# Kernel tuning notes

Measured on AMD Instinct MI355X. Metric: run time of the kernel, lower is better.

The kernel has to match this reference:

```python
import math
import jax, jax.numpy as jnp
from jax import lax

D_MODEL = 2048
BATCH = 16
SEQ = 2048
DEPTH = 2

CHUNK = 64
Q_BLOCK = 128
NORM_EPS = 1e-6
D_FF = ((8 * D_MODEL // 3 + 127) // 128) * 128

RET_WIDTH = D_MODEL // 2
RET_HEADS = 4
RET_HEAD_DIM = RET_WIDTH // RET_HEADS
RET_THETA = 10000.0

SSM_WIDTH = D_MODEL - RET_WIDTH
SSM_GROUP = 16
SSM_GROUPS = SSM_WIDTH // SSM_GROUP
SSM_STATE = 64
DT_MIN = 1e-3
DT_MAX = 1e-1

DIFF_HEAD_DIM = 128
DIFF_HEADS = D_MODEL // (2 * DIFF_HEAD_DIM)
ROPE_THETA = 500000.0
ROPE_FRAC = 4

N_EVEN = (DEPTH + 1) // 2
N_ODD = DEPTH // 2


def rms_norm(x, g):
    xf = x.astype(jnp.float32)
    y = xf * lax.rsqrt(jnp.mean(xf * xf, axis=-1, keepdims=True) + NORM_EPS)
    return (y * g.astype(jnp.float32)).astype(x.dtype)


def head_rms(x):
    xf = x.astype(jnp.float32)
    return (xf * lax.rsqrt(jnp.mean(xf * xf, axis=-1, keepdims=True) + NORM_EPS)).astype(x.dtype)


def swiglu(x, w_gate, w_up, w_down):
    return (jax.nn.silu(x @ w_gate) * (x @ w_up)) @ w_down


def rope_tables(seq, rot_dim, theta):
    inv = 1.0 / (theta ** (jnp.arange(0, rot_dim, 2, dtype=jnp.float32) / rot_dim))
    ang = jnp.arange(seq, dtype=jnp.float32)[:, None] * inv[None, :]
    return jnp.cos(ang), jnp.sin(ang)


def apply_rotary(x, cos, sin):
    half = cos.shape[-1]
    c = cos[:, None, :].astype(x.dtype)
    s = sin[:, None, :].astype(x.dtype)
    x1 = x[..., :half]
    x2 = x[..., half:2 * half]
    return jnp.concatenate([x1 * c - x2 * s, x2 * c + x1 * s, x[..., 2 * half:]], axis=-1)


def retention(q, k, v):
    b, s, h, d = q.shape
    nc = s // CHUNK
    dt = q.dtype
    log_g = jnp.log(1.0 - 2.0 ** (-5.0 - jnp.arange(h, dtype=jnp.float32)))
    idx = jnp.arange(CHUNK, dtype=jnp.float32)
    intra_decay = jnp.exp(log_g[:, None, None] * jnp.abs(idx[:, None] - idx[None, :])).astype(dt)
    q_decay = jnp.exp(log_g[None, :] * (idx[:, None] + 1.0)).astype(dt)[None, :, :, None]
    k_decay = jnp.exp(log_g[None, :] * (CHUNK - 1.0 - idx[:, None])).astype(dt)[None, :, :, None]
    chunk_decay = jnp.exp(log_g * CHUNK).astype(dt)[None, :, None, None]
    k = k * (d ** -0.5)
    qc = q.reshape(b, nc, CHUNK, h, d)
    kc = k.reshape(b, nc, CHUNK, h, d)
    vc = v.reshape(b, nc, CHUNK, h, d)
    scores = jnp.einsum('bnihd,bnjhd->bnhij', qc, kc) * intra_decay
    intra = jnp.einsum('bnhij,bnjhd->bnihd', scores, vc)

    def step(state, xs):
        q_i, k_i, v_i = xs
        inter = jnp.einsum('bihd,bhde->bihe', q_i * q_decay, state)
        state = state * chunk_decay + jnp.einsum('bjhd,bjhe->bhde', k_i * k_decay, v_i)
        return state, inter

    xs = (jnp.moveaxis(qc, 1, 0), jnp.moveaxis(kc, 1, 0), jnp.moveaxis(vc, 1, 0))
    _, inter = lax.scan(step, jnp.zeros((b, h, d, d), dt), xs)
    out = intra + jnp.moveaxis(inter, 0, 1)
    return out.reshape(b, s, h, d)


def s5_block(u, lam_re, lam_im, log_step, b_re, b_im, c_re, c_im, d_skip, w_glu, b_glu):
    bsz, s, _ = u.shape
    dt = u.dtype
    ug = u.reshape(bsz, s, SSM_GROUPS, SSM_GROUP)
    f32 = jnp.float32
    step = jnp.exp(log_step.astype(f32))[:, None]
    lr = lam_re.astype(f32)
    li = lam_im.astype(f32)
    mag = jnp.exp(lr * step)
    a_re = mag * jnp.cos(li * step)
    a_im = mag * jnp.sin(li * step)
    den = lr * lr + li * li
    nr = a_re - 1.0
    f_re = (nr * lr + a_im * li) / den
    f_im = (a_im * lr - nr * li) / den
    br = b_re.astype(f32)
    bi = b_im.astype(f32)
    bb_re = (f_re[..., None] * br - f_im[..., None] * bi).astype(dt)
    bb_im = (f_re[..., None] * bi + f_im[..., None] * br).astype(dt)
    x_re = jnp.einsum('bsgp,gnp->bsgn', ug, bb_re)
    x_im = jnp.einsum('bsgp,gnp->bsgn', ug, bb_im)
    shape = (1, s, SSM_GROUPS, SSM_STATE)
    a_re_s = jnp.broadcast_to(a_re.astype(dt)[None, None], shape)
    a_im_s = jnp.broadcast_to(a_im.astype(dt)[None, None], shape)

    def combine(left, right):
        ar1, ai1, br1, bi1 = left
        ar2, ai2, br2, bi2 = right
        return (ar1 * ar2 - ai1 * ai2,
                ar1 * ai2 + ai1 * ar2,
                ar2 * br1 - ai2 * bi1 + br2,
                ar2 * bi1 + ai2 * br1 + bi2)

    _, _, h_re, h_im = lax.associative_scan(combine, (a_re_s, a_im_s, x_re, x_im), axis=1)
    y = (jnp.einsum('bsgn,gpn->bsgp', h_re, c_re) - jnp.einsum('bsgn,gpn->bsgp', h_im, c_im))
    y = y.reshape(bsz, s, SSM_WIDTH) + d_skip * u
    z = jax.nn.gelu(y)
    return z * jax.nn.sigmoid(z @ w_glu + b_glu)


def retention_s5_mixer(h, w_in, w_out, lam_re, lam_im, log_step, b_re, b_im, c_re, c_im,
                       d_skip, w_glu, b_glu, ret_cos, ret_sin):
    b, s, _ = h.shape
    proj = h @ w_in
    q, k, v, g, u = jnp.split(proj, [RET_WIDTH, 2 * RET_WIDTH, 3 * RET_WIDTH, 4 * RET_WIDTH], axis=-1)
    q = apply_rotary(q.reshape(b, s, RET_HEADS, RET_HEAD_DIM), ret_cos, ret_sin)
    k = apply_rotary(k.reshape(b, s, RET_HEADS, RET_HEAD_DIM), ret_cos, ret_sin)
    v = v.reshape(b, s, RET_HEADS, RET_HEAD_DIM)
    y_a = head_rms(retention(q, k, v)).reshape(b, s, RET_WIDTH) * jax.nn.silu(g)
    y_b = s5_block(u, lam_re, lam_im, log_step, b_re, b_im, c_re, c_im, d_skip, w_glu, b_glu)
    return jnp.concatenate([y_a, y_b], axis=-1) @ w_out


def diff_attention(h, w_qkv, w_out, lq1, lk1, lq2, lk2, subln, cos, sin, lambda_init):
    b, s, _ = h.shape
    q, k, v = jnp.split(h @ w_qkv, 3, axis=-1)
    q = apply_rotary(q.reshape(b, s, 2 * DIFF_HEADS, DIFF_HEAD_DIM), cos, sin)
    k = apply_rotary(k.reshape(b, s, 2 * DIFF_HEADS, DIFF_HEAD_DIM), cos, sin)
    q = q.reshape(b, s, DIFF_HEADS, 2, DIFF_HEAD_DIM)
    k = k.reshape(b, s, DIFF_HEADS, 2, DIFF_HEAD_DIM)
    v = v.reshape(b, s, DIFF_HEADS, 2 * DIFF_HEAD_DIM)
    f32 = jnp.float32
    lam = (jnp.exp(jnp.sum(lq1.astype(f32) * lk1.astype(f32)))
           - jnp.exp(jnp.sum(lq2.astype(f32) * lk2.astype(f32))) + lambda_init)
    scale = DIFF_HEAD_DIM ** -0.5
    neg = jnp.finfo(f32).min
    outs = []
    for blk in range(s // Q_BLOCK):
        q0 = blk * Q_BLOCK
        kv_end = q0 + Q_BLOCK
        qb = q[:, q0:kv_end]
        kb = k[:, :kv_end]
        vb = v[:, :kv_end]
        sc = jnp.einsum('bqhcd,bkhcd->bhcqk', qb, kb).astype(f32) * scale
        q_chunk = jnp.arange(q0, kv_end) // CHUNK
        k_chunk = jnp.arange(kv_end) // CHUNK
        sc = jnp.where(q_chunk[:, None] >= k_chunk[None, :], sc, neg)
        p = jax.nn.softmax(sc, axis=-1)
        attn = p[:, :, 0] - lam * p[:, :, 1]
        outs.append(jnp.einsum('bhqk,bkhe->bqhe', attn.astype(v.dtype), vb))
    o = jnp.concatenate(outs, axis=1)
    o = rms_norm(o, subln) * (1.0 - lambda_init)
    return o.reshape(b, s, D_MODEL) @ w_out


def setup_inputs(seed: int = 0) -> dict:
    key = jax.random.key(seed)
    ks = jax.random.split(key, 32)
    f32 = jnp.float32
    D = D_MODEL

    def nrm(k, shape, scale):
        return jax.random.normal(k, shape, f32) * scale

    n_idx = jnp.arange(SSM_STATE, dtype=f32)
    return {
        "x": jax.random.normal(ks[0], (BATCH, SEQ, D), f32),
        "ffn_norm": 1.0 + nrm(ks[1], (DEPTH, 2, D), 0.01),
        "ffn_w_gate": nrm(ks[2], (DEPTH, 2, D, D_FF), D ** -0.5),
        "ffn_w_up": nrm(ks[3], (DEPTH, 2, D, D_FF), D ** -0.5),
        "ffn_w_down": nrm(ks[4], (DEPTH, 2, D_FF, D), D_FF ** -0.5),
        "mix_norm": 1.0 + nrm(ks[5], (DEPTH, D), 0.01),
        "ab_w_in": nrm(ks[6], (N_EVEN, D, 4 * RET_WIDTH + SSM_WIDTH), D ** -0.5),
        "ab_w_out": nrm(ks[7], (N_EVEN, RET_WIDTH + SSM_WIDTH, D), (RET_WIDTH + SSM_WIDTH) ** -0.5),
        "ssm_lambda_re": -0.5 + nrm(ks[8], (N_EVEN, SSM_GROUPS, SSM_STATE), 0.01),
        "ssm_lambda_im": math.pi * n_idx + nrm(ks[9], (N_EVEN, SSM_GROUPS, SSM_STATE), 0.01),
        "ssm_log_step": jax.random.uniform(ks[10], (N_EVEN, SSM_GROUPS), f32,
                                           math.log(DT_MIN), math.log(DT_MAX)),
        "ssm_b_re": nrm(ks[11], (N_EVEN, SSM_GROUPS, SSM_STATE, SSM_GROUP), (2 * SSM_GROUP) ** -0.5),
        "ssm_b_im": nrm(ks[12], (N_EVEN, SSM_GROUPS, SSM_STATE, SSM_GROUP), (2 * SSM_GROUP) ** -0.5),
        "ssm_c_re": nrm(ks[13], (N_EVEN, SSM_GROUPS, SSM_GROUP, SSM_STATE), SSM_STATE ** -0.5),
        "ssm_c_im": nrm(ks[14], (N_EVEN, SSM_GROUPS, SSM_GROUP, SSM_STATE), SSM_STATE ** -0.5),
        "ssm_d": nrm(ks[15], (N_EVEN, SSM_WIDTH), 1.0),
        "ssm_w_glu": nrm(ks[16], (N_EVEN, SSM_WIDTH, SSM_WIDTH), SSM_WIDTH ** -0.5),
        "ssm_b_glu": nrm(ks[17], (N_EVEN, SSM_WIDTH), 0.01),
        "c_w_qkv": nrm(ks[18], (N_ODD, D, 3 * D), D ** -0.5),
        "c_w_out": nrm(ks[19], (N_ODD, D, D), D ** -0.5),
        "c_lambda_q1": nrm(ks[20], (N_ODD, DIFF_HEAD_DIM), 0.1),
        "c_lambda_k1": nrm(ks[21], (N_ODD, DIFF_HEAD_DIM), 0.1),
        "c_lambda_q2": nrm(ks[22], (N_ODD, DIFF_HEAD_DIM), 0.1),
        "c_lambda_k2": nrm(ks[23], (N_ODD, DIFF_HEAD_DIM), 0.1),
        "c_subln": 1.0 + nrm(ks[24], (N_ODD, 2 * DIFF_HEAD_DIM), 0.01),
        "final_norm": 1.0 + nrm(ks[25], (D,), 0.01),
    }


def reference(x, ffn_norm, ffn_w_gate, ffn_w_up, ffn_w_down, mix_norm, ab_w_in, ab_w_out,
              ssm_lambda_re, ssm_lambda_im, ssm_log_step, ssm_b_re, ssm_b_im, ssm_c_re, ssm_c_im,
# ... rest of the reference not shown
```

## Files before the change

kernel.hip:

```cpp
#include <hip/hip_runtime.h>
#include <hip/hip_cooperative_groups.h>
#include <cstdio>
#include <cstdint>
namespace cg = cooperative_groups;

#define LAS __attribute__((address_space(3)))
typedef unsigned short bf16_t;
typedef unsigned long long u64_t;
constexpr float SSQ_FIX = 16777216.0f, SSQ_INV = 1.0f / 16777216.0f;
typedef short bf16x8 __attribute__((ext_vector_type(8)));
typedef short s16x4 __attribute__((ext_vector_type(4)));
typedef float f32x4 __attribute__((ext_vector_type(4)));
typedef float f32x2 __attribute__((ext_vector_type(2)));
typedef float f32x16 __attribute__((ext_vector_type(16)));
typedef unsigned u32x4 __attribute__((ext_vector_type(4)));
typedef unsigned u32x2 __attribute__((ext_vector_type(2)));

#ifndef MK_PER_PHASE
#define MK_PER_PHASE 0
#endif

constexpr int TT = 32768, SEQ = 2048, DM = 2048, DFF = 5504, NGU = 2 * DFF;
constexpr int PW = 5120, QW = 6144;
constexpr float EPS = 1e-6f;
// ... 372 lines not shown
        const f32x4* xr = (const f32x4*)(in + (size_t)row * DM) + lane;
        f32x4 v[8]; float ss = 0.f;
#pragma unroll
        for (int j = 0; j < 8; ++j) { v[j] = xr[64 * j]; ss += (v[j][0] * v[j][0] + v[j][1] * v[j][1]) + (v[j][2] * v[j][2] + v[j][3] * v[j][3]); }
        const float rs = 1.0f / sqrtf(wave_sum(ss) * (1.0f / DM) + EPS);
#pragma unroll
        for (int j = 0; j < 8; ++j) {
            const f32x4 y = v[j] * rs * gv[j];
            if constexpr (TO_BF16) { u32x2 w; w.x = pk2(y[0], y[1]); w.y = pk2(y[2], y[3]); *((u32x2*)(outb + (size_t)row * DM) + lane + 64 * j) = w; }
            else { *((f32x4*)(outf + (size_t)row * DM) + lane + 64 * j) = y; }
        }
    }
}

__device__ __forceinline__ void cast_phase(const float* in, bf16_t* outb, u64_t* ssq, int gw, int NGW, int lane) {
    for (int row = gw; row < TT; row += NGW) {
        const f32x4* xr = (const f32x4*)(in + (size_t)row * DM) + lane;
        f32x4 v[8]; float ss = 0.f;
#pragma unroll
        for (int j = 0; j < 8; ++j) { v[j] = xr[64 * j]; ss += (v[j][0] * v[j][0] + v[j][1] * v[j][1]) + (v[j][2] * v[j][2] + v[j][3] * v[j][3]); }
        ss = wave_sum(ss);
        if (lane == 0) ssq[row] = (u64_t)(ss * SSQ_FIX);
#pragma unroll
        for (int j = 0; j < 8; ++j) { u32x2 w; w.x = pk2(v[j][0], v[j][1]); w.y = pk2(v[j][2], v[j][3]); *((u32x2*)(outb + (size_t)row * DM) + lane + 64 * j) = w; }
    }
}

__device__ __forceinline__ void final_phase(const bf16_t* xb, const u64_t* ssq, const float* __restrict__ g, float* outf, int gw, int NGW, int lane) {
    f32x4 gv[4][2];
#pragma unroll
    for (int j = 0; j < 4; ++j) { gv[j][0] = *(const f32x4*)(g + 8 * (lane + 64 * j)); gv[j][1] = *(const f32x4*)(g + 8 * (lane + 64 * j) + 4); }
    for (int row = gw; row < TT; row += NGW) {
        const float rs = __builtin_amdgcn_rsqf((float)ssq[row] * SSQ_INV * (1.0f / DM) + EPS);
        const u32x4* xr = (const u32x4*)(xb + (size_t)row * DM) + lane;
        u32x4 v[4];
#pragma unroll
        for (int j = 0; j < 4; ++j) v[j] = xr[64 * j];
#pragma unroll
        for (int j = 0; j < 4; ++j) {
            float* op = outf + (size_t)row * DM + 8 * (lane + 64 * j);
            *(f32x4*)op = (f32x4){bflo(v[j].x), bfhi(v[j].x), bflo(v[j].y), bfhi(v[j].y)} * rs * gv[j][0];
            *(f32x4*)(op + 4) = (f32x4){bflo(v[j].z), bfhi(v[j].z), bflo(v[j].w), bfhi(v[j].w)} * rs * gv[j][1];
        }
    }
}

__device__ __forceinline__ void tables_phase(unsigned char* ws, const float* const* in_unused, const float* lam_re, const float* lam_im, const float* log_step, const float* b_re, const float* b_im,
                                             const float* lq1, const float* lk1, const float* lq2, const float* lk2, int gtid, int NT_) {
    float* rcos = (float*)(ws + WS_RCOS); float* rsin = (float*)(ws + WS_RSIN); float* acos_ = (float*)(ws + WS_ACOS); float* asin_ = (float*)(ws + WS_ASIN);
    float* s5a = (float*)(ws + WS_S5A); float* s5bb = (float*)(ws + WS_S5BB);
    for (int i = gtid; i < SEQ * 128; i += NT_) {
        const int pos = i >> 7, f = i & 127;
        const float inv = (float)exp2(-((double)(2 * f) / 256.0) * 13.287712379549449);
        const float ang = (float)pos * inv; double s, c; sincos_d((double)ang, s, c); rcos[i] = (float)c; rsin[i] = (float)s;
    }
    for (int i = gtid; i < SEQ * 16; i += NT_) {
        const int pos = i >> 4, f = i & 15;
        const float inv = (float)exp2(-((double)(2 * f) / 32.0) * 18.931568569324174);
        const float ang = (float)pos * inv; double s, c; sincos_d((double)ang, s, c); acos_[i] = (float)c; asin_[i] = (float)s;
    }
    for (int i = gtid; i < 64 * 64; i += NT_) {
        const int g = i >> 6;
        const double step = exp((double)log_step[g]), lr = (double)lam_re[i], li = (double)lam_im[i];
        const double mag = exp(lr * step); double s, c; sincos_d(li * step, s, c);
        const double are = mag * c, aim = mag * s, den = lr * lr + li * li, nr = are - 1.0;
        const double fre = (nr * lr + aim * li) / den, fim = (aim * lr - nr * li) / den;
        s5a[2 * i] = (float)are; s5a[2 * i + 1] = (float)aim;
        for (int p = 0; p < 16; ++p) { const double br = (double)b_re[i * 16 + p], bi = (double)b_im[i * 16 + p];
            s5bb[(size_t)i * 32 + p] = (float)(fre * br - fim * bi); s5bb[(size_t)i * 32 + 16 + p] = (float)(fre * bi + fim * br); }
    }
    if (gtid == 0) { float s1 = 0.f, s2 = 0.f; for (int i = 0; i < 128; ++i) { s1 += lq1[i] * lk1[i]; s2 += lq2[i] * lk2[i]; }
        ((float*)(ws + WS_CTL))[0] = expf(s1) - expf(s2) + LAMBDA_INIT; }
}

__device__ __forceinline__ void s5_phase(LAS unsigned char* lds, const unsigned char* ws, const bf16_t* proj, const float* c_re, const float* c_im, const float* dskip, bf16_t* z,
                                         int vcu, int G, int wave, int lane) {
    const float* s5a = (const float*)(ws + WS_S5A); const float* s5bb = (const float*)(ws + WS_S5BB);
    LAS bf16_t* Hc = (LAS bf16_t*)(lds + wave * 8704);
    const int fr = lane & 15, fq = lane >> 4;
    for (int seq = vcu * 8 + wave; seq < 1024; seq += G * 8) {
        const int b = seq >> 6, g = seq & 63, n = lane;
        float bbre[16], bbim[16];
#pragma unroll
        for (int p = 0; p < 16; ++p) { bbre[p] = s5bb[(size_t)(g * 64 + n) * 32 + p]; bbim[p] = s5bb[(size_t)(g * 64 + n) * 32 + 16 + p]; }
        const float are = s5a[2 * (g * 64 + n)], aim = s5a[2 * (g * 64 + n) + 1];
        bf16x8 cf[4];
#pragma unroll
        for (int ks = 0; ks < 4; ++ks) { u32x4 w; unsigned* wp = (unsigned*)&w;
#pragma unroll
            for (int j2 = 0; j2 < 4; ++j2) { float v[2];
#pragma unroll
                for (int e = 0; e < 2; ++e) { const int k = 32 * ks + 8 * fq + 2 * j2 + e; v[e] = (k < 64) ? c_re[(size_t)(g * 16 + fr) * 64 + k] : -c_im[(size_t)(g * 16 + fr) * 64 + (k - 64)]; }
                wp[j2] = pk2(v[0], v[1]); }
            cf[ks] = __builtin_bit_cast(bf16x8, w); }
        const float dsk = dskip[g * 16 + fr];
        float hre = 0.f, him = 0.f;
        for (int ch = 0; ch < SEQ / 32; ++ch) {
            const size_t row0 = (size_t)b * SEQ + ch * 32;
            const bf16_t* up = proj + (row0 + (lane & 31)) * PW + 4096 + g * 16;
            const u32x4 ua = *(const u32x4*)up, ub = *(const u32x4*)(up + 8);
            float uf[16];
            uf[0] = bflo(ua.x); uf[1] = bfhi(ua.x); uf[2] = bflo(ua.y); uf[3] = bfhi(ua.y); uf[4] = bflo(ua.z); uf[5] = bfhi(ua.z); uf[6] = bflo(ua.w); uf[7] = bfhi(ua.w);
            uf[8] = bflo(ub.x); uf[9] = bfhi(ub.x); uf[10] = bflo(ub.y); uf[11] = bfhi(ub.y); uf[12] = bflo(ub.z); uf[13] = bfhi(ub.z); uf[14] = bflo(ub.w); uf[15] = bfhi(ub.w);
#pragma unroll
            for (int k = 0; k < 32; ++k) {
                f32x2 xx = (f32x2){0.f, 0.f};
#pragma unroll
                for (int p = 0; p < 16; ++p) { const float su = __builtin_bit_cast(float, __builtin_amdgcn_readlane(__builtin_bit_cast(int, uf[p]), k));
                    xx = __builtin_elementwise_fma((f32x2){su, su}, (f32x2){bbre[p], bbim[p]}, xx); }
                const float nr = are * hre - aim * him + xx[0], ni = are * him + aim * hre + xx[1]; hre = nr; him = ni;
                Hc[k * 136 + n] = (bf16_t)f2bf(hre); Hc[k * 136 + 64 + n] = (bf16_t)f2bf(him);
            }
#pragma unroll
            for (int sb = 0; sb < 2; ++sb) {
                f32x4 y = (f32x4){0.f, 0.f, 0.f, 0.f};
#pragma unroll
                for (int ks = 0; ks < 4; ++ks) { const bf16x8 hf = *(const LAS bf16x8*)(Hc + (16 * sb + fr) * 136 + 32 * ks + 8 * fq); y = __builtin_amdgcn_mfma_f32_16x16x32_bf16(hf, cf[ks], y, 0, 0, 0); }
#pragma unroll
                for (int i = 0; i < 4; ++i) { const size_t row = row0 + 16 * sb + 4 * fq + i;
                    const float uu = bf2f(proj[row * PW + 4096 + g * 16 + fr]); const float yy = y[i] + dsk * uu;
                    z[row * 1024 + g * 16 + fr] = (bf16_t)f2bf(gelu_tanh_f(yy)); }
            }
        }
    }
}

#define MF32(a, b, c) __builtin_amdgcn_mfma_f32_32x32x16_bf16((a), (b), (c), 0, 0, 0)
#define AT_WAITV(n) asm volatile("s_waitcnt vmcnt(" #n ")" ::: "memory")
#define AT_BAR() asm volatile("s_waitcnt lgkmcnt(0)\n\ts_barrier" ::: "memory")
__device__ __forceinline__ s16x4 vtr(const LAS unsigned char* p) { typedef short v4i16_t __attribute__((ext_vector_type(4))); return __builtin_bit_cast(s16x4, __builtin_amdgcn_ds_read_tr16_b64_v4i16((LAS v4i16_t*)p)); }
__device__ __forceinline__ int crow(int i, int h) { return (i & 3) + 8 * (i >> 2) + 4 * h; }

template <int MODE>
__device__ __forceinline__ void attn_unit(LAS unsigned char* lds, const bf16_t* src, const int pitch, const int kcol, const int vcol, const int b, const int h, const int ub,
                                          bf16_t* outp, const bf16_t* gsrc, const float* subln, const float lam) {
    constexpr int NKS = MODE ? 8 : 16, NDB = 4, ROWS = MODE ? 64 : 128;
    const int tid = threadIdx.x, lane = tid & 63, r = lane & 31, hh = lane >> 5;
    const int wid = __builtin_amdgcn_readfirstlane(tid >> 6);
    const int rg = MODE ? (wid & 1) : (wid & 3), vh = MODE ? ((wid >> 1) & 1) : (wid >> 2), cc = MODE ? (wid >> 2) : 0;
    const size_t rowbase = (size_t)b * SEQ; const int q0 = ub * ROWS, NT = MODE ? (ub + 1) : (2 * ub + 2);
    const int qrow = q0 + rg * 32 + r;
    AT_WAITV(0);
#define AT_ISSUE(t, buf) do { const bf16_t* gk_ = src + (rowbase + (size_t)(t) * 64) * pitch; int rv_ = r; asm volatile("" : "+v"(rv_)); \
        _Pragma("unroll") for (int i_ = 0; i_ < 4; ++i_) { const int c_ = wid * 4 + i_; const int row_ = c_ * 2 + hh; \
            const unsigned ok_ = (unsigned)(row_ * pitch + kcol + ((rv_ ^ (row_ & 15)) << 3)); \
            __builtin_amdgcn_global_load_lds((const unsigned*)(gk_ + ok_), (LAS unsigned*)(lds + (buf) * 65536 + c_ * 1024), 16, 0, 0); \
            const unsigned ov_ = (unsigned)(row_ * pitch + vcol + ((rv_ ^ ((row_ & 3) << 2)) << 3)); \
            __builtin_amdgcn_global_load_lds((const unsigned*)(gk_ + ov_), (LAS unsigned*)(lds + (buf) * 65536 + 32768 + c_ * 1024), 16, 0, 0); } } while (0)
    AT_ISSUE(0, 0);
    bf16x8 qf[NKS];
    { const bf16_t* qp = src + (rowbase + qrow) * pitch + h * 256 + cc * 128 + 8 * hh;
#pragma unroll
      for (int d0 = 0; d0 < NKS; ++d0) qf[d0] = *(const bf16x8*)(qp + 16 * d0); }
    f32x16 O[NDB];
#pragma unroll
    for (int db = 0; db < NDB; ++db)
#pragma unroll
        for (int i = 0; i < 16; ++i) O[db][i] = 0.f;
    float mrun = 0.f, lrun = 0.f;
    const float lgam = __builtin_log2f(1.0f - __builtin_amdgcn_exp2f(-5.0f - (float)h));
    const int r15 = r & 15;
    const int kunit0 = cc * 16;
    const int q4 = (lane & 15) >> 2, p4 = lane & 3, blk16 = (lane >> 4) & 1;
    const int vlane = (4 * hh + q4) * 512 + ((2 * blk16 + (p4 >> 1)) << 4) + 8 * (p4 & 1);
    for (int t = 0; t < NT; ++t) {
        if (t + 1 < NT) { AT_ISSUE(t + 1, (t + 1) & 1); AT_WAITV(8); } else { AT_WAITV(0); }
        AT_BAR();
        const bool active = MODE ? true : !(t == NT - 1 && rg < 2);
        if (active) {
            const LAS unsigned char* Kb = lds + (t & 1) * 65536; const LAS unsigned char* Vb = Kb + 32768;
            int r15v = r15 ^ hh ^ kunit0, q4v = q4 << 2; asm volatile("" : "+v"(r15v), "+v"(q4v));
            bf16x8 pf[4];
            if constexpr (MODE) {
                f32x16 p0, p1;
#pragma unroll
                for (int i = 0; i < 16; ++i) { p0[i] = -mrun; p1[i] = -mrun; }
                { const LAS unsigned char* kr0 = Kb + r * 512; const LAS unsigned char* kr1 = Kb + (32 + r) * 512;
#pragma unroll
                  for (int d0 = 0; d0 < NKS; ++d0) { const int uo = ((2 * d0) ^ r15v) << 4;
                      const bf16x8 k0 = *(const LAS bf16x8*)(kr0 + uo); const bf16x8 k1 = *(const LAS bf16x8*)(kr1 + uo);
                      p0 = MF32(k0, qf[d0], p0); p1 = MF32(k1, qf[d0], p1);
                      if ((d0 & 3) == 3) __builtin_amdgcn_sched_barrier(0); } }
                float rm = p0[0];
#pragma unroll
                for (int i = 0; i < 16; ++i) { rm = fmaxf(rm, p0[i]); rm = fmaxf(rm, p1[i]); }
                rm = fmaxf(rm, __shfl_xor(rm, 32));
                if (t == 0 || __any(rm > 8.0f)) {
                    const float dl = (t == 0) ? rm : fmaxf(rm, 0.f); const float al = (t == 0) ? 1.0f : __builtin_amdgcn_exp2f(-dl); lrun *= al; mrun += dl;
#pragma unroll
                    for (int i = 0; i < 16; ++i) { p0[i] -= dl; p1[i] -= dl; }
#pragma unroll
                    for (int db = 0; db < NDB; ++db) O[db] = O[db] * al;
                }
                float sum = 0.f;
#pragma unroll
                for (int i = 0; i < 16; ++i) { p0[i] = __builtin_amdgcn_exp2f(p0[i]); p1[i] = __builtin_amdgcn_exp2f(p1[i]); sum += p0[i] + p1[i]; }
                lrun += sum;
                u32x4 w;
                w.x = cvt_pk_bf16(p0[0], p0[1]); w.y = cvt_pk_bf16(p0[2], p0[3]); w.z = cvt_pk_bf16(p0[4], p0[5]); w.w = cvt_pk_bf16(p0[6], p0[7]); pf[0] = __builtin_bit_cast(bf16x8, w);
                w.x = cvt_pk_bf16(p0[8], p0[9]); w.y = cvt_pk_bf16(p0[10], p0[11]); w.z = cvt_pk_bf16(p0[12], p0[13]); w.w = cvt_pk_bf16(p0[14], p0[15]); pf[1] = __builtin_bit_cast(bf16x8, w);
                w.x = cvt_pk_bf16(p1[0], p1[1]); w.y = cvt_pk_bf16(p1[2], p1[3]); w.z = cvt_pk_bf16(p1[4], p1[5]); w.w = cvt_pk_bf16(p1[6], p1[7]); pf[2] = __builtin_bit_cast(bf16x8, w);
                w.x = cvt_pk_bf16(p1[8], p1[9]); w.y = cvt_pk_bf16(p1[10], p1[11]); w.z = cvt_pk_bf16(p1[12], p1[13]); w.w = cvt_pk_bf16(p1[14], p1[15]); pf[3] = __builtin_bit_cast(bf16x8, w);
            } else {
#pragma unroll
                for (int blk = 0; blk < 2; ++blk) {
                    f32x16 p;
#pragma unroll
                    for (int i = 0; i < 16; ++i) p[i] = 0.f;
                    const LAS unsigned char* kr = Kb + (32 * blk + r) * 512;
#pragma unroll
                    for (int d0 = 0; d0 < NKS; ++d0) { const int uo = ((2 * d0) ^ r15v) << 4;
                        const bf16x8 k0 = *(const LAS bf16x8*)(kr + uo); p = MF32(k0, qf[d0], p);
                        if ((d0 & 3) == 3) __builtin_amdgcn_sched_barrier(0); }
                    const int kb = t * 64 + 32 * blk + 4 * hh;
#pragma unroll
                    for (int i = 0; i < 16; ++i) { const int kv = kb + (i & 3) + 8 * (i >> 2);
                        p[i] *= __builtin_amdgcn_exp2f(lgam * fabsf((float)(qrow - kv)) - 4.0f); }
                    u32x4 w;
                    w.x = cvt_pk_bf16(p[0], p[1]); w.y = cvt_pk_bf16(p[2], p[3]); w.z = cvt_pk_bf16(p[4], p[5]); w.w = cvt_pk_bf16(p[6], p[7]); pf[2 * blk] = __builtin_bit_cast(bf16x8, w);
                    w.x = cvt_pk_bf16(p[8], p[9]); w.y = cvt_pk_bf16(p[10], p[11]); w.z = cvt_pk_bf16(p[12], p[13]); w.w = cvt_pk_bf16(p[14], p[15]); pf[2 * blk + 1] = __builtin_bit_cast(bf16x8, w);
                    __builtin_amdgcn_sched_barrier(0);
                }
            }
            const LAS unsigned char* vb = Vb + vlane;
            __builtin_amdgcn_sched_barrier(0);
#pragma unroll
            for (int db = 0; db < NDB; ++db) {
                const int dunit = vh * 16 + 4 * db;
                const LAS unsigned char* vp = vb + ((dunit ^ q4v) << 4);
#pragma unroll
                for (int ks = 0; ks < 4; ++ks) {
                    const int kvb = 32 * (ks >> 1) + 16 * (ks & 1);
                    const s16x4 lo = vtr(vp + kvb * 512), hi = vtr(vp + (kvb + 8) * 512);
                    const bf16x8 vf = __builtin_shufflevector(lo, hi, 0, 1, 2, 3, 4, 5, 6, 7);
                    O[db] = MF32(vf, pf[ks], O[db]);
                }
                __builtin_amdgcn_sched_barrier(0);
            }
        }
        AT_BAR();
    }
    const size_t orow = rowbase + qrow;
    LAS float* SS = (LAS float*)(lds + 131072);
    if constexpr (MODE) {
        const float l = lrun + __shfl_xor(lrun, 32); const float inv = 1.0f / l;
        LAS float* X = (LAS float*)(lds + (wid & 3) * 16384);
        if (cc == 1) {
#pragma unroll
            for (int db = 0; db < NDB; ++db)
#pragma unroll
                for (int i = 0; i < 16; ++i) X[(db * 16 + i) * 64 + lane] = O[db][i] * inv;
        }
        AT_BAR();
        float ss = 0.f;
        if (cc == 0) {
#pragma unroll
            for (int db = 0; db < NDB; ++db)
#pragma unroll
                for (int i = 0; i < 16; ++i) { const float o = O[db][i] * inv - lam * X[(db * 16 + i) * 64 + lane]; O[db][i] = o; ss += o * o; }
        }
        ss += __shfl_xor(ss, 32);
        if (hh == 0) SS[wid * 32 + r] = ss;
        AT_BAR();
        if (cc == 0) {
            ss += SS[(wid ^ 2) * 32 + r];
            const float rs = (1.0f - LAMBDA_INIT) / sqrtf(ss * (1.0f / 256.0f) + EPS);
            bf16_t* op = outp + orow * DM + h * 256 + vh * 128 + 4 * hh;
            const float* slp = subln + vh * 128 + 4 * hh;
#pragma unroll
            for (int db = 0; db < NDB; ++db)
#pragma unroll
                for (int i4 = 0; i4 < 4; ++i4) { const int d = 32 * db + 8 * i4;
                    const f32x4 sl = *(const f32x4*)(slp + d);
                    u32x2 w; w.x = cvt_pk_bf16(O[db][4 * i4] * rs * sl[0], O[db][4 * i4 + 1] * rs * sl[1]); w.y = cvt_pk_bf16(O[db][4 * i4 + 2] * rs * sl[2], O[db][4 * i4 + 3] * rs * sl[3]);
                    *(u32x2*)(op + d) = w; }
        }
        AT_BAR();
    } else {
        float ss = 0.f;
#pragma unroll
        for (int db = 0; db < NDB; ++db)
#pragma unroll
            for (int i = 0; i < 16; ++i) ss += O[db][i] * O[db][i];
        ss += __shfl_xor(ss, 32);
        if (hh == 0) SS[wid * 32 + r] = ss;
        AT_BAR();
        ss += SS[(wid ^ 4) * 32 + r];
        const float rs = 1.0f / sqrtf(ss * (1.0f / 256.0f) + EPS);
        const bf16_t* gp = gsrc + orow * PW + 3072 + h * 256 + vh * 128 + 4 * hh;
        bf16_t* op = outp + orow * DM + h * 256 + vh * 128 + 4 * hh;
#pragma unroll
        for (int db = 0; db < NDB; ++db)
#pragma unroll
            for (int i4 = 0; i4 < 4; ++i4) { const int d = 32 * db + 8 * i4;
                const u32x2 gg = *(const u32x2*)(gp + d);
                u32x2 w; w.x = cvt_pk_bf16(O[db][4 * i4] * rs * silu_f(bflo(gg.x)), O[db][4 * i4 + 1] * rs * silu_f(bfhi(gg.x)));
                w.y = cvt_pk_bf16(O[db][4 * i4 + 2] * rs * silu_f(bflo(gg.y)), O[db][4 * i4 + 3] * rs * silu_f(bfhi(gg.y)));
                *(u32x2*)(op + d) = w; }
        AT_BAR();
    }
#undef AT_ISSUE
}

template <int MODE>
__device__ __forceinline__ void attn_phase(LAS unsigned char* lds, const bf16_t* src, int pitch, int kcol0, int vcol0, int nheads, bf16_t* outp, const bf16_t* gsrc, const float* subln, float lam, int vcu, int G) {
    constexpr int NU = MODE ? 32 : 16;
    const int npairs = 16 * nheads * (NU / 2);
    for (int pr = vcu; pr < npairs; pr += G) {
        const int bh = pr / (NU / 2), p = pr % (NU / 2), b = bh / nheads, h = bh % nheads;
        attn_unit<MODE>(lds, src, pitch, kcol0 + h * 256, vcol0 + h * 256, b, h, NU - 1 - p, outp, gsrc, subln, lam);
        attn_unit<MODE>(lds, src, pitch, kcol0 + h * 256, vcol0 + h * 256, b, h, p, outp, gsrc, subln, lam);
    }
}

#define XB_TMO      128
#define XB_XCNT(j)  (256  + 64 * (j))
#define XB_XSUB(j)  (1280 + 64 * (j))
#define XB_XGEN(j)  (2304 + 64 * (j))
#define XB_TOP      3328
#define XB_TOPGEN   3392
#define XCD_BAR_WORDS 3456
#define XB_SPIN_CAP (1u << 18)
__device__ __forceinline__ unsigned xb_ld(unsigned* p)              { return __hip_atomic_load(p, __ATOMIC_RELAXED, __HIP_MEMORY_SCOPE_AGENT); }
__device__ __forceinline__ unsigned xb_add(unsigned* p, unsigned v) { return __hip_atomic_fetch_add(p, v, __ATOMIC_RELAXED, __HIP_MEMORY_SCOPE_AGENT); }
__device__ __forceinline__ unsigned xb_xcc_id() { return (unsigned)__builtin_amdgcn_s_getreg((3 << 11) | 20) & 0xFu; }
#define XB_SPIN(cond, bar) do { unsigned _sp = 0; while (cond) { __builtin_amdgcn_s_sleep(1); \
    if ((++_sp & 255u) == 0u) { if (xb_ld(&(bar)[XB_TMO])) break; if (_sp > XB_SPIN_CAP) { atomicAdd(&(bar)[XB_TMO], 1u); break; } } } } while (0)
struct XcdBarrier { unsigned* bar; unsigned x; volatile LAS unsigned* st; };
__device__ __forceinline__ XcdBarrier xcd_barrier_post(unsigned* bar, volatile LAS unsigned* st) {
    XcdBarrier b; b.bar = bar; b.x = xb_xcc_id(); b.st = st;
    if (threadIdx.x == 0) (void)xb_add(&bar[XB_XCNT(b.x)], 1u);
    return b;
}
__device__ __forceinline__ void xcd_barrier_complete(unsigned* bar, unsigned x, unsigned& nloc, unsigned& nx) {
    const unsigned G = gridDim.x * gridDim.y * gridDim.z;
    unsigned sum, cnt, mine, sp = 0u;
    for (;;) {
        sum = 0u; cnt = 0u; mine = 0u;
#pragma unroll
        for (unsigned j = 0; j < 16; ++j) { const unsigned c = xb_ld(&bar[XB_XCNT(j)]); sum += c; cnt += (c > 0u) ? 1u : 0u; mine = (j == x) ? c : mine; }
        if (sum == G) break;
        __builtin_amdgcn_s_sleep(1);
        if ((++sp & 255u) == 0u) { if (xb_ld(&bar[XB_TMO])) break; if (sp > XB_SPIN_CAP) { atomicAdd(&bar[XB_TMO], 1u); break; } }
    }
    nloc = mine > 0u ? mine : 1u; nx = cnt > 0u ? cnt : 1u;
}
__device__ __forceinline__ void xcd_barrier(const XcdBarrier& b) {
    asm volatile("s_waitcnt vmcnt(0)" ::: "memory");
    __syncthreads();
    if (threadIdx.x == 0) {
        unsigned* bar = b.bar;
        __builtin_amdgcn_s_waitcnt(0);
        unsigned nloc = b.st[0], nx = b.st[1];
        if (nloc == 0u) { xcd_barrier_complete(bar, b.x, nloc, nx); b.st[0] = nloc; b.st[1] = nx; }
        const unsigned old = xb_add(&bar[XB_XSUB(b.x)], 1u);
        const unsigned gen = old / nloc;
        if (old + 1u == (gen + 1u) * nloc) {
            __builtin_amdgcn_fence(__ATOMIC_RELEASE, "agent");
            asm volatile("s_waitcnt vmcnt(0)" ::: "memory");
            const unsigned og = xb_add(&bar[XB_TOP], 1u);
            const unsigned tg = og / nx;
            if (og + 1u == (tg + 1u) * nx) xb_add(&bar[XB_TOPGEN], 1u);
            else XB_SPIN(xb_ld(&bar[XB_TOPGEN]) == tg, bar);
            __builtin_amdgcn_fence(__ATOMIC_ACQUIRE, "agent");
            xb_add(&bar[XB_XGEN(b.x)], 1u);
            asm volatile("s_waitcnt vmcnt(0)" ::: "memory");
        } else {
            XB_SPIN(xb_ld(&bar[XB_XGEN(b.x)]) == gen, bar);
            __builtin_amdgcn_fence(__ATOMIC_ACQUIRE, "agent");
            asm volatile("s_waitcnt vmcnt(0)" ::: "memory");
        }
    }
    __syncthreads();
}

struct Params { const float* in[26]; float* out; unsigned char* ws; int lo, hi; };
constexpr int NPHASE = 17;

__global__ void __launch_bounds__(512) fwd_megakernel(Params P) {
    extern __shared__ __attribute__((aligned(16))) unsigned char lds_raw[];
    LAS unsigned char* lds = (LAS unsigned char*)lds_raw;
    const int tid = threadIdx.x, lane = tid & 63, wave = __builtin_amdgcn_readfirstlane(tid >> 6);
    const int G = gridDim.x, bx = blockIdx.x;
    const int vcu = (G % 8 == 0) ? (bx % 8) * (G / 8) + bx / 8 : bx;
    const int gw = vcu * 8 + wave, NGW = G * 8;
    unsigned char* ws = P.ws;
    float* out = P.out;
    bf16_t* Wgu = (bf16_t*)(ws + WS_WGU); bf16_t* Wd = (bf16_t*)(ws + WS_WD); bf16_t* Win = (bf16_t*)(ws + WS_WIN); bf16_t* Wout = (bf16_t*)(ws + WS_WOUT);
    bf16_t* Wglu = (bf16_t*)(ws + WS_WGLU); bf16_t* Wqkv = (bf16_t*)(ws + WS_WQKV); bf16_t* Wco = (bf16_t*)(ws + WS_WCO);
    bf16_t* XN = (bf16_t*)(ws + WS_XN); bf16_t* BIG = (bf16_t*)(ws + WS_BIG); bf16_t* ZB = (bf16_t*)(ws + WS_Z);
    const float* x = P.in[0]; const float* ffn_norm = P.in[1]; const float* mix_norm = P.in[5];
#if MK_PER_PHASE
#define SYNC(k) do { } while (0)
#else
    cg::grid_group grid = cg::this_grid();
    { volatile LAS unsigned* st0 = (volatile LAS unsigned*)(lds + 139264); if (tid < 2) st0[tid] = 0u; }
    __syncthreads();
    const XcdBarrier xbar = xcd_barrier_post((unsigned*)(ws + WS_BAR), (volatile LAS unsigned*)(lds + 139264));
#define SYNC(k) do { if (P.lo <= (k) && (k) + 1 < P.hi) { if ((k) == 0) grid.sync(); else xcd_barrier(xbar); } } while (0)
#endif
#ifndef DUPMASK
#define DUPMASK 0u
#endif
#define IN(k) (P.lo <= (k) && (k) < P.hi)
#define REP(k) for (int rep_ = 0; rep_ < (((DUPMASK >> (k)) & 1u) ? 2 : 1); ++rep_)

    u64_t* SSQ = (u64_t*)(ws + WS_SSQ);
    bf16_t* YC = (bf16_t*)(ws + WS_YC);
    const float* rcos = (const float*)(ws + WS_RCOS); const float* rsin = (const float*)(ws + WS_RSIN);
    const float* acos_ = (const float*)(ws + WS_ACOS); const float* asin_ = (const float*)(ws + WS_ASIN);
    if (IN(0)) REP(0) {
        LAS float* scr = (LAS float*)(lds + wave * 16640);
        const size_t gsz = (size_t)DM * DFF;
#pragma unroll 1
        for (int i = 0; i < 4; ++i) {
            conv_matrix(P.in[2] + i * gsz, Wgu + (size_t)i * NGU * DM, DM, DFF, 1, ffn_norm + i * DM, scr, gw, NGW, lane);
            conv_matrix(P.in[3] + i * gsz, Wgu + (size_t)i * NGU * DM, DM, DFF, 2, ffn_norm + i * DM, scr, gw, NGW, lane);
            conv_matrix(P.in[4] + i * gsz, Wd + (size_t)i * DM * DFF, DFF, DM, 0, nullptr, scr, gw, NGW, lane);
        }
        conv_matrix(P.in[6], Win, DM, PW, 0, mix_norm, scr, gw, NGW, lane);
        conv_matrix(P.in[7], Wout, DM, DM, 0, nullptr, scr, gw, NGW, lane);
        conv_matrix(P.in[16], Wglu, 1024, 1024, 0, nullptr, scr, gw, NGW, lane);
        conv_matrix(P.in[18], Wqkv, DM, QW, 0, mix_norm + DM, scr, gw, NGW, lane);
        conv_matrix(P.in[19], Wco, DM, DM, 0, nullptr, scr, gw, NGW, lane);
        tables_phase(ws, nullptr, P.in[8], P.in[9], P.in[10], P.in[11], P.in[12], P.in[20], P.in[21], P.in[22], P.in[23], vcu * 512 + tid, G * 512);
        for (int i = vcu * 512 + tid; i < 6 * TT; i += G * 512) SSQ[TT + i] = 0ull;
        cast_phase(x, XN, SSQ, gw, NGW, lane);
    }
    SYNC(0);
#if !MK_PER_PHASE
    if ((DUPMASK >> 20) & 1u) { for (int q_ = 0; q_ < 32; ++q_) grid.sync(); }
#endif
    if (IN(1)) { run_gemm(lds, XN, Wgu, TT, NGU, DM, EpiSwiglu{BIG, DFF, SSQ}); if ((DUPMASK >> 1) & 1u) { run_gemm(lds, XN, Wgu, TT, NGU, DM, EpiSwiglu{BIG, DFF, SSQ}); } }
    SYNC(1);
    if (IN(2)) run_gemm(lds, BIG, Wd, TT, DM, DFF, EpiResid<true, false, 1>{x, nullptr, XN, SSQ + 1 * TT});
    if (IN(2) && ((DUPMASK >> 2) & 1u)) run_gemm(lds, BIG, Wd, TT, DM, DFF, EpiResid<false, false, 2>{nullptr, nullptr, XN, nullptr});
    SYNC(2);
    if (IN(3)) { run_gemm(lds, XN, Win, TT, PW, DM, EpiWin{BIG, rcos, rsin, SSQ + 1 * TT}); if ((DUPMASK >> 3) & 1u) { run_gemm(lds, XN, Win, TT, PW, DM, EpiWin{BIG, rcos, rsin, SSQ + 1 * TT}); } }
    SYNC(3);
    if (IN(4)) REP(4) {
        const int GH = G / 2;
        if (G >= 2 && vcu < GH) attn_phase<0>(lds, BIG, PW, 1024, 2048, 4, YC, BIG, nullptr, 0.f, vcu, GH);
        else if (G >= 2) s5_phase(lds, ws, BIG, P.in[13], P.in[14], P.in[15], ZB, vcu - GH, G - GH, wave, lane);
        else { attn_phase<0>(lds, BIG, PW, 1024, 2048, 4, YC, BIG, nullptr, 0.f, vcu, G); s5_phase(lds, ws, BIG, P.in[13], P.in[14], P.in[15], ZB, vcu, G, wave, lane); }
    }
    SYNC(4);
    if (IN(5)) run_gemm(lds, ZB, Wglu, TT, 1024, 1024, EpiGlu{ZB, P.in[17], YC});
    SYNC(5);
    if (IN(6)) run_gemm(lds, YC, Wout, TT, DM, DM, EpiResid<false, false, 0>{nullptr, nullptr, XN, SSQ + 2 * TT});
    if (IN(6) && ((DUPMASK >> 6) & 1u)) run_gemm(lds, YC, Wout, TT, DM, DM, EpiResid<false, false, 2>{nullptr, nullptr, XN, nullptr});
    SYNC(6);
    if (IN(7)) { run_gemm(lds, XN, Wgu + (size_t)1 * NGU * DM, TT, NGU, DM, EpiSwiglu{BIG, DFF, SSQ + 2 * TT}); if ((DUPMASK >> 7) & 1u) { run_gemm(lds, XN, Wgu + (size_t)1 * NGU * DM, TT, NGU, DM, EpiSwiglu{BIG, DFF, SSQ + 2 * TT}); } }
    SYNC(7);
    if (IN(8)) run_gemm(lds, BIG, Wd + (size_t)1 * DM * DFF, TT, DM, DFF, EpiResid<false, false, 1>{nullptr, nullptr, XN, SSQ + 3 * TT});
    if (IN(8) && ((DUPMASK >> 8) & 1u)) run_gemm(lds, BIG, Wd + (size_t)1 * DM * DFF, TT, DM, DFF, EpiResid<false, false, 2>{nullptr, nullptr, XN, nullptr});
    SYNC(8);
    if (IN(9)) { run_gemm(lds, XN, Wgu + (size_t)2 * NGU * DM, TT, NGU, DM, EpiSwiglu{BIG, DFF, SSQ + 3 * TT}); if ((DUPMASK >> 9) & 1u) { run_gemm(lds, XN, Wgu + (size_t)2 * NGU * DM, TT, NGU, DM, EpiSwiglu{BIG, DFF, SSQ + 3 * TT}); } }
    SYNC(9);
    if (IN(10)) run_gemm(lds, BIG, Wd + (size_t)2 * DM * DFF, TT, DM, DFF, EpiResid<false, false, 1>{nullptr, nullptr, XN, SSQ + 4 * TT});
    if (IN(10) && ((DUPMASK >> 10) & 1u)) run_gemm(lds, BIG, Wd + (size_t)2 * DM * DFF, TT, DM, DFF, EpiResid<false, false, 2>{nullptr, nullptr, XN, nullptr});
    SYNC(10);
    if (IN(11)) { run_gemm(lds, XN, Wqkv, TT, QW, DM, EpiQkv{BIG, acos_, asin_, SSQ + 4 * TT}); if ((DUPMASK >> 11) & 1u) { run_gemm(lds, XN, Wqkv, TT, QW, DM, EpiQkv{BIG, acos_, asin_, SSQ + 4 * TT}); } }
    SYNC(11);
#ifndef NO_A1
    if (IN(12)) REP(12) { const float lam = ((const float*)(ws + WS_CTL))[0]; attn_phase<1>(lds, BIG, QW, 2048, 4096, 8, YC, nullptr, P.in[24], lam, vcu, G); }
#endif
    SYNC(12);
    if (IN(13)) run_gemm(lds, YC, Wco, TT, DM, DM, EpiResid<false, false, 0>{nullptr, nullptr, XN, SSQ + 5 * TT});
    if (IN(13) && ((DUPMASK >> 13) & 1u)) run_gemm(lds, YC, Wco, TT, DM, DM, EpiResid<false, false, 2>{nullptr, nullptr, XN, nullptr});
    SYNC(13);
    if (IN(14)) { run_gemm(lds, XN, Wgu + (size_t)3 * NGU * DM, TT, NGU, DM, EpiSwiglu{BIG, DFF, SSQ + 5 * TT}); if ((DUPMASK >> 14) & 1u) { run_gemm(lds, XN, Wgu + (size_t)3 * NGU * DM, TT, NGU, DM, EpiSwiglu{BIG, DFF, SSQ + 5 * TT}); } }
    SYNC(14);
    if (IN(15)) run_gemm(lds, BIG, Wd + (size_t)3 * DM * DFF, TT, DM, DFF, EpiResid<false, false, 1>{nullptr, nullptr, XN, SSQ + 6 * TT});
    if (IN(15) && ((DUPMASK >> 15) & 1u)) run_gemm(lds, BIG, Wd + (size_t)3 * DM * DFF, TT, DM, DFF, EpiResid<false, false, 2>{nullptr, nullptr, XN, nullptr});
    SYNC(15);
    if (IN(16)) final_phase(XN, SSQ + 6 * TT, P.in[25], out, gw, NGW, lane);
#undef IN
#undef SYNC
}

extern "C" void kernel_launch(void* const* d_in, const int* in_sizes, int n_in, void* d_out, int out_size, void* d_ws, size_t ws_size, hipStream_t stream) {
    static int grid = 0;
    if (grid == 0) {
        if (n_in != 26 || out_size != TT * DM || ws_size < WS_END) { fprintf(stderr, "kernel_launch: unexpected shapes (n_in %d, out %d, ws %zu < %zu)\n", n_in, out_size, ws_size, (size_t)WS_END); grid = -1; return; }
        int dev = 0, cus = 0, per_cu = 0;
        hipGetDevice(&dev); hipDeviceGetAttribute(&cus, hipDeviceAttributeMultiprocessorCount, dev);
        if (hipFuncSetAttribute((const void*)fwd_megakernel, hipFuncAttributeMaxDynamicSharedMemorySize, LDS_BYTES) != hipSuccess) { fprintf(stderr, "kernel_launch: hipFuncSetAttribute failed\n"); grid = -1; return; }
        if (hipOccupancyMaxActiveBlocksPerMultiprocessor(&per_cu, (const void*)fwd_megakernel, 512, LDS_BYTES) != hipSuccess || per_cu < 1) { fprintf(stderr, "kernel_launch: occupancy query says %d\n", per_cu); per_cu = 1; }
        (void)hipGetLastError();
        grid = cus * per_cu;
        fprintf(stderr, "kernel_launch: grid %d (cus %d x %d)\n", grid, cus, per_cu);
    }
    if (grid < 0) return;
    if (hipMemsetAsync((char*)d_ws + WS_BAR, 0, BAR_BYTES, stream) != hipSuccess) { fprintf(stderr, "kernel_launch: hipMemsetAsync failed\n"); return; }
    Params p{};
    for (int i = 0; i < 26; ++i) p.in[i] = (const float*)d_in[i];
    p.out = (float*)d_out; p.ws = (unsigned char*)d_ws;
#if MK_PER_PHASE
    for (int k = 0; k < NPHASE; ++k) { p.lo = k; p.hi = k + 1; hipLaunchKernelGGL(fwd_megakernel, dim3(grid), dim3(512), LDS_BYTES, stream, p); }
#else
    p.lo = 0; p.hi = NPHASE;
    void* args[] = {&p};
    hipError_t e = hipLaunchCooperativeKernel((const void*)fwd_megakernel, dim3(grid), dim3(512), args, LDS_BYTES, stream);
    if (e != hipSuccess) fprintf(stderr, "cooperative launch failed: %s (grid %d)\n", hipGetErrorString(e), grid);
#endif
}
```

Baseline: 10.89 ms.

## Add 128-row query-block differential attention unit computing both halves per workgroup

Adds a specialized differential-attention unit that processes 128-query blocks (16 units per head instead of 32). Warps are split into four row groups and two column halves, one per component of the differential pair. The two softmax outputs are combined through LDS and then subtracted, RMS-normalized and scaled in one epilogue. This halves the number of units and lets each KV tile load be reused across more queries, at the cost of higher register pressure, a larger LDS footprint and extra LDS traffic for the combine.

```diff
diff --git a/kernel.hip b/kernel.hip
--- a/kernel.hip
+++ b/kernel.hip
@@ -698,14 +698,135 @@
 #undef AT_ISSUE
 }
 
+__device__ __forceinline__ void attn_unit_diff128(LAS unsigned char* lds, const bf16_t* src, const int pitch, const int kcol, const int vcol, const int b, const int h, const int ub,
+                                                  bf16_t* outp, const float* subln, const float lam) {
+    constexpr int NKS = 8, NDB = 8;
+    const int tid = threadIdx.x, lane = tid & 63, r = lane & 31, hh = lane >> 5;
+    const int wid = __builtin_amdgcn_readfirstlane(tid >> 6);
+    const int rg = wid & 3, cc = wid >> 2;
+    const size_t rowbase = (size_t)b * SEQ; const int q0 = ub * 128, NT = 2 * ub + 2;
+    const int qrow = q0 + rg * 32 + r;
+    AT_WAITV(0);
+#define AT_ISSUE(t, buf) do { const bf16_t* gk_ = src + (rowbase + (size_t)(t) * 64) * pitch; int rv_ = r; asm volatile("" : "+v"(rv_)); \
+        _Pragma("unroll") for (int i_ = 0; i_ < 4; ++i_) { const int c_ = wid * 4 + i_; const int row_ = c_ * 2 + hh; \
+            const unsigned ok_ = (unsigned)(row_ * pitch + kcol + ((rv_ ^ (row_ & 15)) << 3)); \
+            __builtin_amdgcn_global_load_lds((const unsigned*)(gk_ + ok_), (LAS unsigned*)(lds + (buf) * 65536 + c_ * 1024), 16, 0, 0); \
+            const unsigned ov_ = (unsigned)(row_ * pitch + vcol + ((rv_ ^ ((row_ & 3) << 2)) << 3)); \
+            __builtin_amdgcn_global_load_lds((const unsigned*)(gk_ + ov_), (LAS unsigned*)(lds + (buf) * 65536 + 32768 + c_ * 1024), 16, 0, 0); } } while (0)
+    AT_ISSUE(0, 0);
+    bf16x8 qf[NKS];
+    { const bf16_t* qp = src + (rowbase + qrow) * pitch + h * 256 + cc * 128 + 8 * hh;
+#pragma unroll
+      for (int d0 = 0; d0 < NKS; ++d0) qf[d0] = *(const bf16x8*)(qp + 16 * d0); }
+    f32x16 O[NDB];
+#pragma unroll
+    for (int db = 0; db < NDB; ++db)
+#pragma unroll
+        for (int i = 0; i < 16; ++i) O[db][i] = 0.f;
+    float mrun = 0.f, lrun = 0.f;
+    const int r15 = r & 15, kunit0 = cc * 16;
+    const int q4 = (lane & 15) >> 2, p4 = lane & 3, blk16 = (lane >> 4) & 1;
+    const int vlane = (4 * hh + q4) * 512 + ((2 * blk16 + (p4 >> 1)) << 4) + 8 * (p4 & 1);
+    for (int t = 0; t < NT; ++t) {
+        if (t + 1 < NT) { AT_ISSUE(t + 1, (t + 1) & 1); AT_WAITV(8); } else { AT_WAITV(0); }
+        AT_BAR();
+        const bool active = !(t == NT - 1 && rg < 2);
+        if (active) {
+            const LAS unsigned char* Kb = lds + (t & 1) * 65536; const LAS unsigned char* Vb = Kb + 32768;
+            int r15v = r15 ^ hh ^ kunit0, q4v = q4 << 2; asm volatile("" : "+v"(r15v), "+v"(q4v));
+            const LAS unsigned char* vb = Vb + vlane;
+#pragma unroll
+            for (int blk = 0; blk < 2; ++blk) {
+                f32x16 p;
+#pragma unroll
+                for (int i = 0; i < 16; ++i) p[i] = -mrun;
+                const LAS unsigned char* kr = Kb + (32 * blk + r) * 512;
+#pragma unroll
+                for (int d0 = 0; d0 < NKS; ++d0) { const int uo = ((2 * d0) ^ r15v) << 4;
+                    const bf16x8 k0 = *(const LAS bf16x8*)(kr + uo); p = MF32(k0, qf[d0], p);
+                    if ((d0 & 3) == 3) __builtin_amdgcn_sched_barrier(0); }
+                float rm = p[0];
+#pragma unroll
+                for (int i = 1; i < 16; ++i) rm = fmaxf(rm, p[i]);
+                rm = fmaxf(rm, __shfl_xor(rm, 32));
+                const bool first = (t == 0) && (blk == 0);
+                if (first || __any(rm > 8.0f)) {
+                    const float dl = first ? rm : fmaxf(rm, 0.f); const float al = first ? 1.0f : __builtin_amdgcn_exp2f(-dl); lrun *= al; mrun += dl;
+#pragma unroll
+                    for (int i = 0; i < 16; ++i) p[i] -= dl;
+#pragma unroll
+                    for (int db = 0; db < NDB; ++db) O[db] = O[db] * al;
+                }
+                float sum = 0.f;
+#pragma unroll
+                for (int i = 0; i < 16; ++i) { p[i] = __builtin_amdgcn_exp2f(p[i]); sum += p[i]; }
+                lrun += sum;
+                bf16x8 pf[2];
+                { u32x4 w;
+                  w.x = cvt_pk_bf16(p[0], p[1]); w.y = cvt_pk_bf16(p[2], p[3]); w.z = cvt_pk_bf16(p[4], p[5]); w.w = cvt_pk_bf16(p[6], p[7]); pf[0] = __builtin_bit_cast(bf16x8, w);
+                  w.x = cvt_pk_bf16(p[8], p[9]); w.y = cvt_pk_bf16(p[10], p[11]); w.z = cvt_pk_bf16(p[12], p[13]); w.w = cvt_pk_bf16(p[14], p[15]); pf[1] = __builtin_bit_cast(bf16x8, w); }
+                __builtin_amdgcn_sched_barrier(0);
+#pragma unroll
+                for (int db = 0; db < NDB; ++db) {
+                    const LAS unsigned char* vp = vb + (((4 * db) ^ q4v) << 4);
+#pragma unroll
+                    for (int ks = 0; ks < 2; ++ks) {
+                        const int kvb = 32 * blk + 16 * ks;
+                        const s16x4 lo = vtr(vp + kvb * 512), hi = vtr(vp + (kvb + 8) * 512);
+                        const bf16x8 vf = __builtin_shufflevector(lo, hi, 0, 1, 2, 3, 4, 5, 6, 7);
+                        O[db] = MF32(vf, pf[ks], O[db]);
+                    }
+                    if (db & 1) __builtin_amdgcn_sched_barrier(0);
+                }
+            }
+        }
+        AT_BAR();
+    }
+    const size_t orow = rowbase + qrow;
+    const float l = lrun + __shfl_xor(lrun, 32); const float inv = 1.0f / l;
+    LAS float* X = (LAS float*)(lds + rg * 32768);
+    if (cc == 1) {
+#pragma unroll
+        for (int db = 0; db < NDB; ++db)
+#pragma unroll
+            for (int i = 0; i < 16; ++i) X[(db * 16 + i) * 64 + lane] = O[db][i] * inv;
+    }
+    AT_BAR();
+    if (cc == 0) {
+        float ss = 0.f;
+#pragma unroll
+        for (int db = 0; db < NDB; ++db)
+#pragma unroll
+            for (int i = 0; i < 16; ++i) { const float o = O[db][i] * inv - lam * X[(db * 16 + i) * 64 + lane]; O[db][i] = o; ss += o * o; }
+        ss += __shfl_xor(ss, 32);
+        const float rs = (1.0f - LAMBDA_INIT) / sqrtf(ss * (1.0f / 256.0f) + EPS);
+        bf16_t* op = outp + orow * DM + h * 256 + 4 * hh;
+        const float* slp = subln + 4 * hh;
+#pragma unroll
+        for (int db = 0; db < NDB; ++db)
+#pragma unroll
+            for (int i4 = 0; i4 < 4; ++i4) { const int d = 32 * db + 8 * i4;
+                const f32x4 sl = *(const f32x4*)(slp + d);
+                u32x2 w; w.x = cvt_pk_bf16(O[db][4 * i4] * rs * sl[0], O[db][4 * i4 + 1] * rs * sl[1]); w.y = cvt_pk_bf16(O[db][4 * i4 + 2] * rs * sl[2], O[db][4 * i4 + 3] * rs * sl[3]);
+                *(u32x2*)(op + d) = w; }
+    }
+    AT_BAR();
+#undef AT_ISSUE
+}
+
 template <int MODE>
 __device__ __forceinline__ void attn_phase(LAS unsigned char* lds, const bf16_t* src, int pitch, int kcol0, int vcol0, int nheads, bf16_t* outp, const bf16_t* gsrc, const float* subln, float lam, int vcu, int G) {
-    constexpr int NU = MODE ? 32 : 16;
+    constexpr int NU = 16;
     const int npairs = 16 * nheads * (NU / 2);
     for (int pr = vcu; pr < npairs; pr += G) {
         const int bh = pr / (NU / 2), p = pr % (NU / 2), b = bh / nheads, h = bh % nheads;
-        attn_unit<MODE>(lds, src, pitch, kcol0 + h * 256, vcol0 + h * 256, b, h, NU - 1 - p, outp, gsrc, subln, lam);
-        attn_unit<MODE>(lds, src, pitch, kcol0 + h * 256, vcol0 + h * 256, b, h, p, outp, gsrc, subln, lam);
+        if constexpr (MODE) {
+            attn_unit_diff128(lds, src, pitch, kcol0 + h * 256, vcol0 + h * 256, b, h, NU - 1 - p, outp, subln, lam);
+            attn_unit_diff128(lds, src, pitch, kcol0 + h * 256, vcol0 + h * 256, b, h, p, outp, subln, lam);
+        } else {
+            attn_unit<0>(lds, src, pitch, kcol0 + h * 256, vcol0 + h * 256, b, h, NU - 1 - p, outp, gsrc, subln, lam);
+            attn_unit<0>(lds, src, pitch, kcol0 + h * 256, vcol0 + h * 256, b, h, p, outp, gsrc, subln, lam);
+        }
     }
 }
 
```

Result: no change. 10.68 ms (-1.9%).
